# Performance work log

Hardware: AMD Instinct MI355X
Metric: run time of the kernel (lower is better)

Reference implementation:

```python
import math
import jax
import jax.numpy as jnp
from jax import lax

D_MODEL = 1024
BATCH = 4
SEQ = 8192
DEPTH = 2

CTX_LEN = 256
GRID_W = 64
RMS_EPS = 1e-6
N_MOD = 6
D_FF = 4 * D_MODEL

RWKV_HEAD = 64
RWKV_W = D_MODEL // 4
RWKV_HEADS = RWKV_W // RWKV_HEAD
DECAY_LORA = 32
AAA_LORA = 32
GATE_LORA = 64
RWKV_COLS = 3 * RWKV_W + DECAY_LORA + AAA_LORA + GATE_LORA
LNX_EPS = 64e-5

GDN_HEAD = 128
GDN_W = D_MODEL // 2
GDN_HEADS = GDN_W // GDN_HEAD
GDN_CONV = 5
GDN_CHUNK = 64
GDN_COLS = 4 * GDN_W + 4 * GDN_HEADS

FNET_CH = 64
FNET_W = D_MODEL - RWKV_W - GDN_W
FNET_GROUPS = FNET_W // FNET_CH

MIX_W = RWKV_W + GDN_W + FNET_W
IN_COLS = RWKV_COLS + GDN_COLS + FNET_W


def rmsnorm(x, g, eps=RMS_EPS):
    xf = x.astype(jnp.float32)
    y = xf * lax.rsqrt(jnp.mean(xf * xf, axis=-1, keepdims=True) + eps)
    return (y * g.astype(jnp.float32)).astype(x.dtype)


def l2norm(x, eps=1e-6):
    xf = x.astype(jnp.float32)
    return xf * lax.rsqrt(jnp.sum(xf * xf, axis=-1, keepdims=True) + eps)


def modulate(h, shift, scale):
    return h * (1 + scale) + shift


def qshift_grid(u, rows):
    b, t, ch = u.shape
    g = u.reshape(b, rows, GRID_W, ch // 4, 4)
    p = jnp.pad(g, ((0, 0), (1, 1), (1, 1), (0, 0), (0, 0)))
    sh = jnp.stack([p[:, 1:-1, :-2, :, 0], p[:, 1:-1, 2:, :, 1],
                    p[:, :-2, 1:-1, :, 2], p[:, 2:, 1:-1, :, 3]], axis=-1)
    return sh.reshape(b, t, ch)


def bishift_seq(u):
    b, t, ch = u.shape
    g = u.reshape(b, t, ch // 2, 2)
    p = jnp.pad(g, ((0, 0), (1, 1), (0, 0), (0, 0)))
    sh = jnp.stack([p[:, :-2, :, 0], p[:, 2:, :, 1]], axis=-1)
    return sh.reshape(b, t, ch)


def dwconv_centred(u, w):
    ch = u.shape[-1]
    kw = w.shape[0]
    return lax.conv_general_dilated(u, w[:, None, :].astype(u.dtype), window_strides=(1,),
                                    padding=[(kw // 2, kw // 2)],
                                    dimension_numbers=('NWC', 'WIO', 'NWC'),
                                    feature_group_count=ch)


def rwkv7_scan(r, w, k, v, kk, a, s0):
    def step(s, inp):
        r_t, w_t, k_t, v_t, kk_t, a_t = inp
        sa = jnp.einsum('bhvk,bhk->bhv', s, kk_t)
        s = (s * w_t[:, :, None, :] - sa[..., None] * (kk_t * a_t)[:, :, None, :]
             + v_t[..., None] * k_t[:, :, None, :])
        return s, jnp.einsum('bhvk,bhk->bhv', s, r_t)
    xs = tuple(jnp.moveaxis(z, 1, 0) for z in (r, w, k, v, kk, a))
    s, o = lax.scan(step, s0, xs)
    return jnp.moveaxis(o, 0, 1), s


def gdn_chunk_scan(q, k, v, g, beta, s0):
    b, t, h, dk = q.shape
    dv = v.shape[-1]
    cs = GDN_CHUNK
    n = t // cs

    def blocks(z):
        z = z.reshape((b, n, cs) + z.shape[2:])
        return jnp.moveaxis(jnp.moveaxis(z, 1, 0), 3, 2)

    qc, kc, vc, bc = blocks(q), blocks(k), blocks(v), blocks(beta)
    gc = jnp.cumsum(blocks(g), axis=-1)
    idx = jnp.arange(cs)
    incl = idx[:, None] >= idx[None, :]
    strict = idx[:, None] > idx[None, :]
    diff = gc[..., :, None] - gc[..., None, :]
    decay = jnp.where(incl, jnp.exp(jnp.where(incl, diff, 0.0)), 0.0)
    kb = kc * bc[..., None]
    lmat = jnp.where(strict, jnp.einsum('nbhik,nbhjk->nbhij', kb, kc) * decay, 0.0)
    amat = lmat + jnp.eye(cs, dtype=lmat.dtype)
    rhs = jnp.concatenate([vc * bc[..., None], kb * jnp.exp(gc)[..., None]], axis=-1)
    sol = lax.linalg.triangular_solve(amat, rhs, left_side=True, lower=True,
                                      unit_diagonal=True)
    uc, wc = sol[..., :dv], sol[..., dv:]
    qk = jnp.einsum('nbhik,nbhjk->nbhij', qc, kc) * decay

    def step(s, inp):
        q_i, k_i, u_i, w_i, g_i, qk_i = inp
        v_new = u_i - jnp.einsum('bhck,bhkv->bhcv', w_i, s)
        o = (jnp.einsum('bhck,bhkv->bhcv', q_i * jnp.exp(g_i)[..., None], s)
             + jnp.einsum('bhij,bhjv->bhiv', qk_i, v_new))
        g_last = g_i[..., -1]
        s = (s * jnp.exp(g_last)[..., None, None]
             + jnp.einsum('bhck,bhcv->bhkv', k_i * jnp.exp(g_last[..., None] - g_i)[..., None], v_new))
        return s, o

    s, o = lax.scan(step, s0, (qc, kc, uc, wc, gc, qk))
    o = jnp.moveaxis(jnp.moveaxis(o, 2, 3), 0, 1).reshape(b, t, h, dv)
    return o, s


def _flip(z, rev):
    return jnp.flip(z, axis=1) if rev else z


def rwkv_mixer(u, shift_fn, s_init, mu, w0, w_up, a0, a_up, g_up, k_k, k_a, r_k, lnx_g, lnx_b):
    b, t, _ = u.shape
    W, H, N = RWKV_W, RWKV_HEADS, RWKV_HEAD
    u = u.astype(jnp.float32)
    u = u + mu * (shift_fn(u) - u)
    r, k, v = u[..., :W], u[..., W:2 * W], u[..., 2 * W:3 * W]
    wd = u[..., 3 * W:3 * W + DECAY_LORA]
    ad = u[..., 3 * W + DECAY_LORA:3 * W + DECAY_LORA + AAA_LORA]
    gd = u[..., 3 * W + DECAY_LORA + AAA_LORA:]
    heads = lambda z: z.reshape(b, t, H, N)
    kk = l2norm(heads(k * k_k), eps=1e-12)
    gate = jax.nn.sigmoid(gd) @ g_up
    rh, vh = heads(r), heads(v)
    outs, bonus, states = [], [], []
    for d in range(2):
        rev = d == 1
        w_log = -jax.nn.softplus(-(w0[d] + jnp.tanh(wd) @ w_up[d])) - 0.5
        dec = jnp.exp(-jnp.exp(w_log))
        a = jax.nn.sigmoid(a0[d] + ad @ a_up[d])
        kd = heads(k * (1 + (a - 1) * k_a))
        o, s = rwkv7_scan(_flip(rh, rev), _flip(heads(dec), rev), _flip(kd, rev),
                          _flip(vh, rev), _flip(kk, rev), _flip(heads(a), rev), s_init[d])
        outs.append(_flip(o, rev))
        states.append(s)
        bonus.append(jnp.sum(rh * kd * r_k, axis=-1, keepdims=True) * vh)
    o = outs[0] + outs[1]
    mean = jnp.mean(o, axis=-1, keepdims=True)
    var = jnp.mean(jnp.square(o - mean), axis=-1, keepdims=True)
    o = ((o - mean) * lax.rsqrt(var + LNX_EPS)).reshape(b, t, W) * lnx_g + lnx_b
    o = (o + (bonus[0] + bonus[1]).reshape(b, t, W)) * gate
    return o, (states[0], states[1])


def gdn_mixer(u, s_init, conv_w, a_log, dt_bias, norm_g):
    b, t, _ = u.shape
    W, H, Dh = GDN_W, GDN_HEADS, GDN_HEAD
    qkv = jax.nn.silu(dwconv_centred(u[..., :3 * W], conv_w)).astype(jnp.float32)
    heads = lambda z: z.reshape(b, t, H, Dh)
    q = l2norm(heads(qkv[..., :W])) * (Dh ** -0.5)
    k = l2norm(heads(qkv[..., W:2 * W]))
    v = heads(qkv[..., 2 * W:])
    z = heads(u[..., 3 * W:4 * W]).astype(jnp.float32)
    sc = u[..., 4 * W:].astype(jnp.float32).reshape(b, t, 4, H)
    outs, states = [], []
    for d in range(2):
        rev = d == 1
        beta = jax.nn.sigmoid(sc[:, :, d])
        gl = -jnp.exp(a_log[d].astype(jnp.float32)) * jax.nn.softplus(sc[:, :, 2 + d] + dt_bias[d])
        o, s = gdn_chunk_scan(_flip(q, rev), _flip(k, rev), _flip(v, rev), _flip(gl, rev),
                              _flip(beta, rev), s_init[d])
        outs.append(_flip(o, rev))
        states.append(s)
    o = rmsnorm(outs[0] + outs[1], norm_g) * jax.nn.silu(z)
    return o.reshape(b, t, W), (states[0], states[1])


def fourier_mixer(u, w_f):
    b, t, _ = u.shape
    g = u.astype(jnp.float32).reshape(b, t, FNET_GROUPS, FNET_CH)
    f = jnp.fft.fft2(g, axes=(1, 3), norm='ortho').real
    return jnp.einsum('btgc,gcd->btgd', f, w_f).reshape(b, t, FNET_W)


def sq_relu_mlp(h, w1, w2):
    a = jax.nn.relu(h @ w1)
    return (a * a) @ w2


def setup_inputs(seed: int = 0) -> dict:
    key = jax.random.key(seed)
    ks = jax.random.split(key, 32)
    f32 = jnp.float32
    L, D = DEPTH, D_MODEL

    def nrm(i, shape, scale):
        return jax.random.normal(ks[i], shape, f32) * scale

    def uni(i, shape, lo, hi):
        return jax.random.uniform(ks[i], shape, f32, lo, hi)

    dt = jnp.exp(uni(23, (L, 2, GDN_HEADS), math.log(1e-3), math.log(1e-1)))
    return {
        'x': nrm(0, (BATCH, SEQ, D), 1.0),
        'c': nrm(1, (BATCH, D), 1.0),
        'ctx': nrm(2, (BATCH, CTX_LEN, D), 1.0),
        'c_ctx': nrm(3, (D,), 1.0),
        'norm1_g': 1.0 + nrm(4, (L, D), 0.02),
        'norm2_g': 1.0 + nrm(5, (L, D), 0.02),
        'w_mod': nrm(6, (L, D, N_MOD * D), 0.5 * D ** -0.5),
        'b_mod': nrm(7, (L, N_MOD * D), 0.02),
        'w_in': nrm(8, (L, D, IN_COLS), D ** -0.5),
        'w_out': nrm(9, (L, MIX_W, D), MIX_W ** -0.5),
        'rk_mu': uni(10, (L, RWKV_COLS), 0.0, 1.0),
        'rk_w0': uni(11, (L, 2, RWKV_W), -6.0, -0.5),
        'rk_w_up': nrm(12, (L, 2, DECAY_LORA, RWKV_W), 0.5 * DECAY_LORA ** -0.5),
        'rk_a0': nrm(13, (L, 2, RWKV_W), 0.1),
        'rk_a_up': nrm(14, (L, 2, AAA_LORA, RWKV_W), 0.5 * AAA_LORA ** -0.5),
        'rk_g_up': nrm(15, (L, GATE_LORA, RWKV_W), GATE_LORA ** -0.5),
        'rk_k_k': 0.85 + nrm(16, (L, RWKV_W), 0.02),
        'rk_k_a': 1.0 + nrm(17, (L, RWKV_W), 0.02),
        'rk_r_k': nrm(18, (L, RWKV_HEADS, RWKV_HEAD), 0.1),
        'rk_lnx_g': 1.0 + nrm(19, (L, RWKV_W), 0.02),
        'rk_lnx_b': nrm(20, (L, RWKV_W), 0.02),
        'gd_conv_w': nrm(21, (L, GDN_CONV, 3 * GDN_W), GDN_CONV ** -0.5),
        'gd_a_log': jnp.log(uni(22, (L, 2, GDN_HEADS), 1.0, 16.0)),
        'gd_dt_bias': dt + jnp.log(-jnp.expm1(-dt)),
        'gd_norm_g': 1.0 + nrm(24, (L, GDN_HEAD), 0.02),
        'fn_w': nrm(25, (L, FNET_GROUPS, FNET_CH, FNET_CH), FNET_CH ** -0.5),
        'mlp_w1': nrm(26, (L, D, D_FF), D ** -0.5),
        'mlp_w2': nrm(27, (L, D_FF, D), D_FF ** -0.5),
        'final_g': 1.0 + nrm(28, (D,), 0.02),
    }


def reference(x, c, ctx, c_ctx, norm1_g, norm2_g, w_mod, b_mod, w_in, w_out,
              rk_mu, rk_w0, rk_w_up, rk_a0, rk_a_up, rk_g_up, rk_k_k, rk_k_a, rk_r_k,
              rk_lnx_g, rk_lnx_b, gd_conv_w, gd_a_log, gd_dt_bias, gd_norm_g, fn_w,
              mlp_w1, mlp_w2, final_g):
    b = x.shape[0]
    rows = x.shape[1] // GRID_W
    grid_shift = lambda u: qshift_grid(u, rows)
    r_end = RWKV_COLS
    g_end = RWKV_COLS + GDN_COLS
    zero_r = jnp.zeros((b, RWKV_HEADS, RWKV_HEAD, RWKV_HEAD), jnp.float32)
    zero_g = jnp.zeros((b, GDN_HEADS, GDN_HEAD, GDN_HEAD), jnp.float32)
    xl, xc = x, ctx
    for l in range(DEPTH):
        last = l == DEPTH - 1
        m = (jax.nn.silu(c) @ w_mod[l] + b_mod[l]).reshape(b, N_MOD, 1, D_MODEL)
        mc = (jax.nn.silu(c_ctx) @ w_mod[l] + b_mod[l]).reshape(N_MOD, D_MODEL)
        rk = (rk_mu[l], rk_w0[l], rk_w_up[l], rk_a0[l], rk_a_up[l], rk_g_up[l],
              rk_k_k[l], rk_k_a[l], rk_r_k[l], rk_lnx_g[l], rk_lnx_b[l])
# ... rest of the reference not shown
```

## Files before the change

kernel.hip:

```cpp
#include <hip/hip_runtime.h>
#include <hip/hip_cooperative_groups.h>
#include <cstdio>
#include <cstdint>
namespace cg = cooperative_groups;
namespace pg8 {
#define PG8_LAS __attribute__((address_space(3)))
typedef unsigned short bf16_t;
typedef short bf16x8 __attribute__((ext_vector_type(8)));
typedef float f32x4 __attribute__((ext_vector_type(4)));
typedef unsigned u32x4 __attribute__((ext_vector_type(4)));
constexpr int BM = 256, BK = 64, HALF = 128, HTB = HALF * BK * 2  , STAGE_BYTES = 8 * HTB, NXCD = 8, WGM = 8;

__host__ __device__ __forceinline__ int lds_byte(int r, int c) { const int st = (r >> 4) * 2 + (c >> 5), rr = r & 15, cc = c & 31, ob = rr * 64 + cc * 2; return st * 1024 + (ob ^ (((ob >> 9) & 1) << 5)); }
__host__ __device__ __forceinline__ void stage_rc(int b, int& R, int& C) { const int st = b / 1024, sb = b % 1024, swz = sb ^ (((sb >> 9) & 1) << 5); R = (st >> 1) * 16 + swz / 64; C = (st & 1) * 32 + (swz % 64) / 2; }
__host__ __device__ __forceinline__ int perm32(int rho) { const int n = rho >> 4, i = rho & 15; return 8 * (i >> 2) + 4 * n + (i & 3); }

struct Unit { int pm, pn; };
struct Gemm { const bf16_t* A; const bf16_t* Bt; int M, N, K; };

struct StaticOrder {
    int nM, nN, nwg, G, c;
    __host__ __device__ void init(int M, int N, int G_, int c_) { nM = M / BM; nN = N / BM; nwg = nM * nN; G = G_; c = c_; }
    __host__ __device__ bool next(int i, Unit& u) const {
        const long L = (long)i * G + c; if (L >= nwg) return false;
// ... 19 lines not shown
            for (int m = 0; m < 4; ++m) { bf16_t* rowp = O + (size_t)(row0 + ai * HALF + m * 16) * ldc + col0;
#pragma unroll
                for (int bj = 0; bj < 2; ++bj) { f32x4 v0 = acc[ai][bj][m][0], v1 = acc[ai][bj][m][1];
                    if (ACT == 1) {
#pragma unroll
                        for (int e = 0; e < 4; ++e) { float a = v0[e] > 0.f ? v0[e] : 0.f; v0[e] = a * a; float b = v1[e] > 0.f ? v1[e] : 0.f; v1[e] = b * b; } }
                    u32x4 w; w.x = cvt_pk_bf16(v0[0], v0[1]); w.y = cvt_pk_bf16(v0[2], v0[3]); w.z = cvt_pk_bf16(v1[0], v1[1]); w.w = cvt_pk_bf16(v1[2], v1[3]);
                    *(u32x4*)(rowp + bj * HALF) = w; } }
    }
};
struct EpiResid {
    static constexpr bool PERM = true, AFTER_DRAIN = false;
    const float* rin_lat; const float* rin_ctx; float* rout_lat; float* rout_ctx; const float* gate;
    __device__ __forceinline__ void operator()(const f32x4 (&acc)[2][2][4][2], const Unit& u, int wr, int wc, int fr, int fq) const {
        const bool lat = u.pm < 128; const int bb = lat ? (u.pm >> 5) : 4;
        const int rbase = (lat ? u.pm * 256 : (u.pm - 128) * 256) + wr * 64 + fr;
        const float* rin = lat ? rin_lat : rin_ctx; float* rout = lat ? rout_lat : rout_ctx;
        const int col0 = u.pn * BM + wc * 32 + 8 * fq;
        const float* gv = gate + bb * 6144 + col0;
        f32x4 g[2][2];
#pragma unroll
        for (int bj = 0; bj < 2; ++bj)
#pragma unroll
            for (int n = 0; n < 2; ++n) g[bj][n] = *(const f32x4*)(gv + bj * HALF + 4 * n);
#pragma unroll
        for (int ai = 0; ai < 2; ++ai)
#pragma unroll
            for (int m = 0; m < 4; ++m) { const size_t ro = (size_t)(rbase + ai * HALF + m * 16) * 1024 + col0;
#pragma unroll
                for (int bj = 0; bj < 2; ++bj) {
                    const f32x4 x0 = *(const f32x4*)(rin + ro + bj * HALF), x1 = *(const f32x4*)(rin + ro + bj * HALF + 4);
                    *(f32x4*)(rout + ro + bj * HALF) = x0 + g[bj][0] * acc[ai][bj][m][0];
                    *(f32x4*)(rout + ro + bj * HALF + 4) = x1 + g[bj][1] * acc[ai][bj][m][1]; } }
    }
};
template <class Epi, class Sched, bool ALIGN_EPI = false, bool SP2 = false>
__device__ __forceinline__ void gemm_phase(PG8_LAS unsigned char* lds, const Gemm g, const Sched& S, const Epi& E) {
    int tid_l = threadIdx.x; asm volatile("" : "+v"(tid_l));
    const int tid = tid_l, wid = __builtin_amdgcn_readfirstlane(tid >> 6), lane = tid & 63, wr = wid >> 2, wc = wid & 3, fr = lane & 15, fq = lane >> 4;
    const int K = g.K, nt = K / BK;
    unsigned voffA[2], voffB[2];
#pragma unroll
    for (int i = 0; i < 2; ++i) { int R, C; stage_rc(tid * 16 + i * 8192, R, C); const int Rb = Epi::PERM ? ((R & ~31) + perm32(R & 31)) : R;
        voffA[i] = (unsigned)(R * K + C) * 2u; voffB[i] = (unsigned)(Rb * K + C) * 2u; }
    const size_t kstep = (size_t)(BK * 2);
    const size_t hstep = (size_t)HALF * K * 2;
    const size_t tstep = 2 * hstep;
    const unsigned ldsw = (unsigned)wid * 1024u;
    const int aoff = lds_byte(wr * 64 + fr, fq * 8), boff = lds_byte(wc * 32 + fr, fq * 8);
#define PG8_SA(b, h) (((b) * 2 + (h)) * HTB)
#define PG8_SB(b, h) ((4 + (b) * 2 + (h)) * HTB)
#define PG8_STAGE(bufoff, gbase, voff) do { _Pragma("unroll") for (int _i = 0; _i < 2; ++_i) \
        __builtin_amdgcn_global_load_lds((const unsigned*)((const char*)(gbase) + (voff)[_i]), (PG8_LAS unsigned*)(lds + (bufoff) + ldsw + _i * 8192), 16, 0, 0); } while (0)
#define PG8_LDA(dst, b, h) do { _Pragma("unroll") for (int m = 0; m < 4; ++m) _Pragma("unroll") for (int k = 0; k < 2; ++k) dst[m][k] = *(const PG8_LAS bf16x8*)(lds + PG8_SA(b, h) + aoff + m * 2048 + k * 1024); } while (0)
#define PG8_LDB(dst, b, h) do { _Pragma("unroll") for (int n = 0; n < 2; ++n) _Pragma("unroll") for (int k = 0; k < 2; ++k) dst[n][k] = *(const PG8_LAS bf16x8*)(lds + PG8_SB(b, h) + boff + n * 2048 + k * 1024); } while (0)
#define PG8_MMA(ai, bj, At, Bt) do { __builtin_amdgcn_s_setprio(1); _Pragma("unroll") for (int m = 0; m < 4; ++m) _Pragma("unroll") for (int n = 0; n < 2; ++n) _Pragma("unroll") for (int k = 0; k < 2; ++k) \
        acc[ai][bj][m][n] = __builtin_amdgcn_mfma_f32_16x16x32_bf16(Bt[n][k], At[m][k], acc[ai][bj][m][n], 0, 0, 0); __builtin_amdgcn_s_setprio(0); } while (0)
#define PG8_WAIT_V(n) asm volatile("s_waitcnt vmcnt(" #n ")" ::: "memory")
#define PG8_WAIT_L(n) asm volatile("s_waitcnt lgkmcnt(" #n ")" ::: "memory")
#define PG8_BAR __builtin_amdgcn_s_barrier()
#define PG8_SCHED __builtin_amdgcn_sched_barrier(0)
    Unit cur, nxt; int ui = 0;
    if (!S.next(0, cur)) return;
    f32x4 acc[2][2][4][2];
#pragma unroll
    for (int a = 0; a < 2; ++a)
// ... 85 lines not shown
#undef PG8_BAR
#undef PG8_SCHED
}
}
typedef unsigned short bf16_t;
typedef short bf16x8 __attribute__((ext_vector_type(8)));
typedef float f32x4 __attribute__((ext_vector_type(4)));
constexpr int NB = 4, T = 8192, TC = 256, D = 1024, DFF = 4096;
constexpr int ML = NB * T, MC = NB * TC, M = ML + MC;
constexpr int LDU = 3584;
constexpr int NPLAIN = 2960, WIN_N = 3216;
constexpr int C_GQ = 896, C_GK = 1408, C_GV = 1920, C_GZ = 2432, C_GS = 2944, C_FZ = 2960;
constexpr size_t MiB = 1u << 20;
constexpr size_t WS_MOD = MiB / 2;
constexpr size_t WS_BC = 3 * MiB / 4;
constexpr size_t WS_WIN = 2 * MiB;
constexpr size_t WS_WOUT = 16 * MiB;
constexpr size_t WS_W1 = 20 * MiB;
constexpr size_t WS_W2 = 36 * MiB;
constexpr size_t WS_XC = 52 * MiB;
constexpr size_t WS_HN = 56 * MiB;
constexpr size_t WS_MID = 56 * MiB;
constexpr size_t WS_OR = 88 * MiB;
constexpr size_t WS_U = 122 * MiB;
constexpr size_t WS_OG = 353 * MiB;
constexpr size_t WS_Y = 419 * MiB;
constexpr size_t WS_H = 122 * MiB;
constexpr size_t WS_END = 485 * MiB;
constexpr size_t WS_BARW = 0;
constexpr int LDS_XB = 159680;
constexpr size_t WS_SBR = 485 * MiB;
constexpr size_t WS_SBG = 487 * MiB;
constexpr size_t WS_END2 = 495 * MiB;
constexpr int LDS_BYTES = 159744;
constexpr int NPH = 18;

struct Prm { const float* in[29]; float* out; unsigned char* ws; int ph_lo, ph_hi; };

__device__ __forceinline__ bf16_t f2bf(float f) { const __bf16 b = (__bf16)f; return __builtin_bit_cast(unsigned short, b); }
__device__ __forceinline__ float bf2f(bf16_t h) { return __uint_as_float(((unsigned)h) << 16); }
__device__ __forceinline__ unsigned pk2(float lo, float hi) { return pg8::cvt_pk_bf16(lo, hi); }
__device__ __forceinline__ float bfe(const uint4& q, int e) { const unsigned w = (e < 2) ? q.x : (e < 4) ? q.y : (e < 6) ? q.z : q.w; return (e & 1) ? __uint_as_float(w & 0xffff0000u) : __uint_as_float(w << 16); }
__device__ __forceinline__ uint4 pack8(const float* v) { uint4 o; o.x = pk2(v[0], v[1]); o.y = pk2(v[2], v[3]); o.z = pk2(v[4], v[5]); o.w = pk2(v[6], v[7]); return o; }
__device__ __forceinline__ float wave_sum(float v) {
#pragma unroll
    for (int o = 1; o < 64; o <<= 1) v += __shfl_xor(v, o);
    return v;
}
__device__ __forceinline__ float fexp(float x) { return __expf(x); }
__device__ __forceinline__ float frcp(float x) { return __builtin_amdgcn_rcpf(x); }
__device__ __forceinline__ float sigmoidf_(float x) { return frcp(1.f + fexp(-x)); }
__device__ __forceinline__ float softplusf_(float z) { const float e = fexp(z); return z > 20.f ? z : (e < 1e-3f ? e * (1.f - 0.5f * e) : __logf(1.f + e)); }
__device__ __forceinline__ float ftanh(float x) { return 1.f - 2.f * frcp(1.f + fexp(2.f * x)); }
__device__ __forceinline__ float siluf_(float x) { return x * frcp(1.f + fexp(-x)); }
__device__ __forceinline__ float shx1(float v) { return __int_as_float(__builtin_amdgcn_ds_swizzle(__float_as_int(v), 0x041F)); }
__device__ __forceinline__ float shx2(float v) { return __int_as_float(__builtin_amdgcn_ds_swizzle(__float_as_int(v), 0x081F)); }
__device__ __forceinline__ float shx4(float v) { return __int_as_float(__builtin_amdgcn_ds_swizzle(__float_as_int(v), 0x101F)); }
typedef unsigned long long u64_t;
__device__ __forceinline__ void st_gran(u64_t* g, unsigned epoch, float v) { __hip_atomic_store(g, ((u64_t)epoch << 32) | (u64_t)__float_as_uint(v), __ATOMIC_RELAXED, __HIP_MEMORY_SCOPE_AGENT); }
template <int N>
__device__ __forceinline__ void recv_gran(const u64_t* g, unsigned epoch, float (&out)[N]) {
    unsigned spins = 0;
    for (;;) { bool ok = true;
#pragma unroll
        for (int k = 0; k < N; ++k) { const u64_t x = __hip_atomic_load(g + k * 512, __ATOMIC_RELAXED, __HIP_MEMORY_SCOPE_AGENT); out[k] = __uint_as_float((unsigned)x); ok = ok && ((unsigned)(x >> 32) == epoch); }
        if (ok || ++spins > (1u << 20)) break; __builtin_amdgcn_s_sleep(2); }
// ... 123 lines not shown
        } else {
            const int f = it - 192; const int l = f >> 7, g = (f >> 5) & 3, part = (f >> 4) & 1, kc = f & 15;
            float* PP = (float*)lds; float* WCH = PP + 64 * 65; float* WF = WCH + 64 * 65; float* TB = WF + 64 * 65;
            for (int e = tid; e < 4096; e += 512) { const int r = e >> 6, c = e & 63;
                WF[r * 65 + c] = p.in[25][((size_t)(l * 4 + g) * 64 + r) * 64 + c];
                WCH[r * 65 + c] = p.in[8][((size_t)l * 1024 + kc * 64 + r) * WIN_N + NPLAIN + g * 64 + c]; }
            if (tid < 64) { float s, c; sincospif((float)tid / 32.f, &s, &c); TB[tid] = 0.125f * (part ? -s : c); }
            __syncthreads();
            { const int c = tid >> 3, d0 = (tid & 7) * 8; float acc[8];
#pragma unroll
              for (int e = 0; e < 8; ++e) acc[e] = 0.f;
              for (int c2 = 0; c2 < 64; ++c2) { const float tb = TB[(c * c2) & 63];
#pragma unroll
                  for (int e = 0; e < 8; ++e) acc[e] += tb * WF[c2 * 65 + d0 + e]; }
#pragma unroll
              for (int e = 0; e < 8; ++e) PP[c * 65 + d0 + e] = acc[e]; }
            __syncthreads();
            { const int d = tid >> 3, ko = tid & 7; float acc[8];
#pragma unroll
              for (int e = 0; e < 8; ++e) acc[e] = 0.f;
              for (int c = 0; c < 64; ++c) { const float pv = PP[c * 65 + d];
#pragma unroll
                  for (int e = 0; e < 8; ++e) acc[e] += WCH[(ko * 8 + e) * 65 + c] * pv; }
              bf16_t* wt = (bf16_t*)(ws + WS_WIN) + ((size_t)l * LDU + C_FZ + part * 256 + g * 64 + d) * 1024 + kc * 64 + ko * 8;
              *(uint4*)wt = pack8(acc); }
            __syncthreads();
        }
    }
    { const int gt = bid * 512 + tid, NG = G * 512; const uint4 z = {0u, 0u, 0u, 0u};
      for (int e = gt; e < 2 * 112 * 128; e += NG) { const int l = e / (112 * 128), r = e % (112 * 128);
          *(uint4*)((bf16_t*)(ws + WS_WIN) + ((size_t)l * LDU + 3472) * 1024 + (size_t)r * 8) = z; } }
    if (bid == 0) { const uint4 z = {0u, 0u, 0u, 0u}; for (int e = tid; e < 16384 / 16; e += 512) *(uint4*)(ws + WS_BARW + (size_t)e * 16) = z; }
    { const int gt = bid * 512 + tid, NG = G * 512; const uint4 z = {0u, 0u, 0u, 0u};
      for (int e = gt; e < (int)((WS_END2 - WS_SBR) / 16); e += NG) *(uint4*)(ws + WS_SBR + (size_t)e * 16) = z; }
    float* scr = (float*)(lds + wave * 8448);
    const int gw = bid * 8 + wave, NGW = G * 8;
    for (int it = gw; it < 2 * 6096; it += NGW) {
        const int l = it / 6096; int r = it % 6096;
        if (r < 1488) { transpose_item(p.in[8] + (size_t)l * 1024 * WIN_N, 1024, WIN_N, NPLAIN, (bf16_t*)(ws + WS_WIN) + (size_t)l * LDU * 1024, scr, r, lane); continue; } r -= 1488;
        if (r < 512) { transpose_item(p.in[9] + (size_t)l * 1024 * 1024, 1024, 1024, 1024, (bf16_t*)(ws + WS_WOUT) + (size_t)l * 1024 * 1024, scr, r, lane); continue; } r -= 512;
        if (r < 2048) { transpose_item(p.in[26] + (size_t)l * 1024 * 4096, 1024, 4096, 4096, (bf16_t*)(ws + WS_W1) + (size_t)l * 4096 * 1024, scr, r, lane); continue; } r -= 2048;
        transpose_item(p.in[27] + (size_t)l * 4096 * 1024, 4096, 1024, 1024, (bf16_t*)(ws + WS_W2) + (size_t)l * 1024 * 4096, scr, r, lane);
    }
    __syncthreads();
}

__device__ __forceinline__ void norm_phase(const Prm& p, int l, int mode, int tid, int G) {
    const int wave = tid >> 6, lane = tid & 63; const int gw = blockIdx.x * 8 + wave, NGW = G * 8;
    const int nrows = (mode == 2 || (mode == 1 && l == 1)) ? ML : M;
    const float* gvec = mode == 2 ? p.in[28] : (mode == 1 ? p.in[5] + l * 1024 : p.in[4] + l * 1024);
    const float* modb = (const float*)(p.ws + WS_MOD) + (size_t)l * 5 * 6144;
    bf16_t* HN = (bf16_t*)(p.ws + WS_HN);
    const bool first = (l == 0 && mode == 0);
    for (int row = gw; row < nrows; row += NGW) {
        const bool lat = row < ML; const int bb = lat ? (row >> 13) : 4;
        const float* src = lat ? ((first ? p.in[0] : p.out) + (size_t)row * 1024) : ((first ? p.in[2] : (const float*)(p.ws + WS_XC)) + (size_t)(row - ML) * 1024);
        f32x4 v[4]; float ss = 0.f;
#pragma unroll
        for (int j = 0; j < 4; ++j) { v[j] = *(const f32x4*)(src + j * 256 + lane * 4); ss += (v[j][0] * v[j][0] + v[j][1] * v[j][1]) + (v[j][2] * v[j][2] + v[j][3] * v[j][3]); }
        const float rinv = rsqrtf(wave_sum(ss) * (1.f / 1024.f) + 1e-6f);
        if (mode == 2) {
#pragma unroll
            for (int j = 0; j < 4; ++j) { const f32x4 g = *(const f32x4*)(gvec + j * 256 + lane * 4); *(f32x4*)(p.out + (size_t)row * 1024 + j * 256 + lane * 4) = v[j] * rinv * g; }
        } else {
            const float* sh = modb + bb * 6144 + (mode ? 3 : 0) * 1024; const float* sc = modb + bb * 6144 + (mode ? 4 : 1) * 1024;
#pragma unroll
            for (int j = 0; j < 4; ++j) { const int c = j * 256 + lane * 4; const f32x4 g = *(const f32x4*)(gvec + c), s1 = *(const f32x4*)(sh + c), s2 = *(const f32x4*)(sc + c);
                const f32x4 y = (v[j] * rinv * g) * (s2 + 1.f) + s1;
                uint2 o; o.x = pk2(y[0], y[1]); o.y = pk2(y[2], y[3]); *(uint2*)(HN + (size_t)row * 1024 + c) = o; }
        }
    }
}

__device__ __forceinline__ void lerp8(const bf16_t* U, size_t row, int col, bool isctx, int t, const float* mu, float* out) {
    const bf16_t* bp = U + row * LDU + col;
    const uint4 own = *(const uint4*)bp; const uint4 z = {0u, 0u, 0u, 0u};
    uint4 n0, n1, n2, n3;
// ... 494 lines not shown
    const int bid = blockIdx.x; const int ntile = (l == 0) ? M / 64 : ML / 64;
    if (bid < ntile) { bf16_t* GUPt = (bf16_t*)lds;
        for (int e = tid; e < 64 * 256; e += 512) { const int q = e >> 8, c = e & 255; GUPt[c * 72 + q] = f2bf(p.in[15][((size_t)l * 64 + q) * 256 + c]); }
        __syncthreads();
#ifdef PROBE_RPOST
        for (int rp = 0; rp < PROBE_RPOST; ++rp)
#endif
        for (int tile = bid; tile < ntile; tile += G) rwkv_post_tile(p, l, tile, lds, tid); }
#ifdef PROBE_GPOST
    for (int rp = 0; rp < PROBE_GPOST; ++rp)
#endif
    for (int tile = bid; tile < ntile; tile += G) gdn_post_tile(p, l, tile, tid);
    __syncthreads();
    if (bid < 512) { bf16_t* A2 = (bf16_t*)lds;
        for (int e = tid; e < 128 * 128; e += 512) { const int f2 = e >> 7, t2 = e & 127; const int m = (f2 * t2) & 127; const float s = __builtin_amdgcn_sinf((float)m * (1.f / 128.f)), c = __builtin_amdgcn_cosf((float)m * (1.f / 128.f));
            A2[f2 * 264 + t2] = f2bf(c); A2[f2 * 264 + 128 + t2] = f2bf(s); }
        __syncthreads();
        for (int it = bid; it < 512; it += G) fft2_item(p, it, lds, tid); }
    if (l == 0 && bid >= G - 64) fftc_item(p, bid - (G - 64), lds, tid);
}

#ifndef PHMASK
#define PHMASK 0x3ffff
#endif
#define PH_IN(k) (((PHMASK >> (k)) & 1) && lo <= (k) && (k) < hi)
#ifndef DUPMASK
#define DUPMASK 0
#endif
#define PH_REP(k) for (int rep_ = 0; rep_ <= ((DUPMASK >> (k)) & 1); ++rep_)
#define PH_SYNC(k) do { if (PH_IN(k) && PH_IN((k) + 1)) { if ((k) == 0) grid.sync(); else xcd_barrier(xbar); } } while (0)
template <int L>
__device__ __forceinline__ void layer_phases(const Prm& p, cg::grid_group& grid, const XcdBarrier& xbar, unsigned char* lds, int lo, int hi) {
    constexpr int l = L; constexpr int base = 1 + 8 * L;
    if (PH_IN(base + 0)) PH_REP(base + 0) { int tid = threadIdx.x; asm volatile("" : "+v"(tid)); norm_phase(p, l, 0, tid, gridDim.x); }
    PH_SYNC(base + 0);
    if (PH_IN(base + 1)) PH_REP(base + 1) { unsigned char* ws = p.ws; const int G = gridDim.x, bid = blockIdx.x;
        pg8::Gemm g{(const bf16_t*)(ws + WS_HN), (const bf16_t*)(ws + WS_WIN) + (size_t)l * LDU * 1024, M, LDU, 1024}; pg8::StaticOrder S; S.init(M, LDU, G, bid);
        pg8::EpiBf16<0> E{(bf16_t*)(ws + WS_U), LDU};
        pg8::gemm_phase<pg8::EpiBf16<0>, pg8::StaticOrder, true, true>((PG8_LAS unsigned char*)lds, g, S, E); }
    PH_SYNC(base + 1);
    if (PH_IN(base + 2)) PH_REP(base + 2) { int tid = threadIdx.x; asm volatile("" : "+v"(tid)); const int G = gridDim.x, bid = blockIdx.x;
        if (G >= 256) { if (bid < 128) rwkv_scan(p, l, bid >> 2, bid & 3, 4, lds, tid); else if (bid < 256) gdn_scan(p, l, (bid - 128) >> 2, bid & 3, 4, lds, tid);
            if (bid < 128) for (int it = bid; it < 512; it += 128) fft1_item(p, it, lds, tid); }
        else { if (bid < 32) rwkv_scan(p, l, bid, 0, 1, lds, tid); else if (bid < 64) gdn_scan(p, l, bid - 32, 0, 1, lds, tid);
            else for (int it = bid - 64; it < 512; it += G - 64) fft1_item(p, it, lds, tid); } }
    PH_SYNC(base + 2);
    if (PH_IN(base + 3)) PH_REP(base + 3) { int tid = threadIdx.x; asm volatile("" : "+v"(tid)); post_phase(p, l, lds, tid, gridDim.x); }
    PH_SYNC(base + 3);
    if (PH_IN(base + 4)) PH_REP(base + 4) { unsigned char* ws = p.ws; const int G = gridDim.x, bid = blockIdx.x; const float* modl = (const float*)(ws + WS_MOD) + (size_t)l * 5 * 6144;
        constexpr int Mg = (l == 0) ? M : ML;
        pg8::Gemm g{(const bf16_t*)(ws + WS_Y), (const bf16_t*)(ws + WS_WOUT) + (size_t)l * 1024 * 1024, Mg, 1024, 1024}; pg8::StaticOrder S; S.init(Mg, 1024, G, bid);
        pg8::EpiResid E{l == 0 ? p.in[0] : p.out, l == 0 ? p.in[2] : (const float*)(ws + WS_XC), p.out, (float*)(ws + WS_XC), modl + 2 * 1024};
        pg8::gemm_phase<pg8::EpiResid, pg8::StaticOrder, true, true>((PG8_LAS unsigned char*)lds, g, S, E); }
    PH_SYNC(base + 4);
    if (PH_IN(base + 5)) PH_REP(base + 5) { int tid = threadIdx.x; asm volatile("" : "+v"(tid)); norm_phase(p, l, 1, tid, gridDim.x); }
    PH_SYNC(base + 5);
    if (PH_IN(base + 6)) PH_REP(base + 6) { unsigned char* ws = p.ws; const int G = gridDim.x, bid = blockIdx.x; constexpr int Mg = (l == 0) ? M : ML;
        pg8::Gemm g{(const bf16_t*)(ws + WS_HN), (const bf16_t*)(ws + WS_W1) + (size_t)l * 4096 * 1024, Mg, DFF, 1024}; pg8::StaticOrder S; S.init(Mg, DFF, G, bid);
        pg8::EpiBf16<1> E{(bf16_t*)(ws + WS_H), DFF};
        pg8::gemm_phase<pg8::EpiBf16<1>, pg8::StaticOrder, true, true>((PG8_LAS unsigned char*)lds, g, S, E); }
    PH_SYNC(base + 6);
    if (PH_IN(base + 7)) PH_REP(base + 7) { unsigned char* ws = p.ws; const int G = gridDim.x, bid = blockIdx.x; const float* modl = (const float*)(ws + WS_MOD) + (size_t)l * 5 * 6144; constexpr int Mg = (l == 0) ? M : ML;
        pg8::Gemm g{(const bf16_t*)(ws + WS_H), (const bf16_t*)(ws + WS_W2) + (size_t)l * 1024 * 4096, Mg, 1024, DFF}; pg8::StaticOrder S; S.init(Mg, 1024, G, bid);
        pg8::EpiResid E{p.out, (const float*)(ws + WS_XC), p.out, (float*)(ws + WS_XC), modl + 5 * 1024};
        pg8::gemm_phase<pg8::EpiResid, pg8::StaticOrder, true, true>((PG8_LAS unsigned char*)lds, g, S, E); }
    PH_SYNC(base + 7);
}
__global__ void __launch_bounds__(512, 2) mega_fwd(Prm p) {
    extern __shared__ __attribute__((aligned(16))) unsigned char lds[];
    cg::grid_group grid = cg::this_grid();
    const int lo = p.ph_lo, hi = p.ph_hi;
    if (threadIdx.x < 2) ((volatile LAS unsigned*)((LAS unsigned char*)lds + LDS_XB))[threadIdx.x] = 0u;
    __syncthreads();
#ifdef EXTRA_SYNCS
    for (int es = 0; es < EXTRA_SYNCS; ++es) grid.sync();
#endif
    if (PH_IN(0)) PH_REP(0) { int tid = threadIdx.x; asm volatile("" : "+v"(tid)); prep_phase(p, lds, tid, gridDim.x); }
    if (PH_IN(0) && PH_IN(1)) grid.sync();
    const XcdBarrier xbar = xcd_barrier_post((unsigned*)(p.ws + WS_BARW), (volatile LAS unsigned*)((LAS unsigned char*)lds + LDS_XB));
    layer_phases<0>(p, grid, xbar, lds, lo, hi);
    layer_phases<1>(p, grid, xbar, lds, lo, hi);
    if (PH_IN(NPH - 1)) { int tid = threadIdx.x; asm volatile("" : "+v"(tid)); norm_phase(p, 1, 2, tid, gridDim.x); }
}

#ifndef MK_SPLIT
#define MK_SPLIT 0
#endif
extern "C" void kernel_launch(void* const* d_in, const int* in_sizes, int n_in, void* d_out, int out_size, void* d_ws, size_t ws_size, hipStream_t stream) {
    static int grid = 0;
    if (grid == 0) {
        int dev = 0, cus = 0, per_cu = 0;
        if (n_in != 29 || out_size != ML * D || ws_size < WS_END2) { fprintf(stderr, "kernel_launch: unexpected problem shape (n_in %d out %d ws %zu)\n", n_in, out_size, ws_size); grid = -1; return; }
        hipGetDevice(&dev); hipDeviceGetAttribute(&cus, hipDeviceAttributeMultiprocessorCount, dev);
        if (hipFuncSetAttribute((const void*)mega_fwd, hipFuncAttributeMaxDynamicSharedMemorySize, LDS_BYTES) != hipSuccess) { fprintf(stderr, "kernel_launch: hipFuncSetAttribute failed\n"); grid = -1; return; }
        if (hipOccupancyMaxActiveBlocksPerMultiprocessor(&per_cu, (const void*)mega_fwd, 512, LDS_BYTES) != hipSuccess || per_cu < 1) { fprintf(stderr, "kernel_launch: occupancy query says %d blocks per CU\n", per_cu); grid = -1; return; }
        grid = cus * 1;
        if (grid > 256) grid = 256;
        if (grid < 128) { fprintf(stderr, "kernel_launch: needs >= 128 CUs\n"); grid = -1; return; }
    }
    if (grid < 0) return;
    Prm prm{};
    for (int i = 0; i < 29; ++i) prm.in[i] = (const float*)d_in[i];
    prm.out = (float*)d_out; prm.ws = (unsigned char*)d_ws;
#if MK_SPLIT
    for (int ph = 0; ph < NPH; ++ph) { prm.ph_lo = ph; prm.ph_hi = ph + 1; void* args[] = {&prm};
        hipError_t e = hipLaunchCooperativeKernel((const void*)mega_fwd, dim3(grid), dim3(512), args, LDS_BYTES, stream);
        if (e != hipSuccess) { fprintf(stderr, "kernel_launch: launch failed: %s\n", hipGetErrorString(e)); break; } }
#else
    prm.ph_lo = 0; prm.ph_hi = NPH; void* args[] = {&prm};
    hipError_t e = hipLaunchCooperativeKernel((const void*)mega_fwd, dim3(grid), dim3(512), args, LDS_BYTES, stream);
    if (e != hipSuccess) fprintf(stderr, "kernel_launch: cooperative launch failed: %s (grid %d)\n", hipGetErrorString(e), grid);
#endif
}
```

Baseline: 3.802 ms.

## Fuse RMSNorm and modulation into residual GEMM epilogues, dropping norm phases

The residual-add epilogue now also writes the bf16 input for the next GEMM: it multiplies by the norm gain times (1+scale) and atomically accumulates per-row sum of squares. The next GEMM applies the deferred rsqrt per row and adds a precomputed shift-times-weight bias. This removes the standalone norm phases and their grid syncs for later layers and the MLP. It adds atomics, an extra workspace region, bias precomputation in the first phase, and bf16 rounding of the unnormalised activations.

```diff
diff --git a/kernel.hip b/kernel.hip
--- a/kernel.hip
+++ b/kernel.hip
@@ -75,6 +75,64 @@
                     const f32x4 x0 = *(const f32x4*)(rin + ro + bj * HALF), x1 = *(const f32x4*)(rin + ro + bj * HALF + 4);
                     *(f32x4*)(rout + ro + bj * HALF) = x0 + g[bj][0] * acc[ai][bj][m][0];
                     *(f32x4*)(rout + ro + bj * HALF + 4) = x1 + g[bj][1] * acc[ai][bj][m][1]; } }
+    }
+};
+struct EpiResidN {
+    static constexpr bool PERM = true, AFTER_DRAIN = false;
+    const float* rin_lat; const float* rin_ctx; float* rout_lat; float* rout_ctx; const float* gate;
+    bf16_t* XB; float* SS; const float* gvec; const float* scn;
+    __device__ __forceinline__ void operator()(const f32x4 (&acc)[2][2][4][2], const Unit& u, int wr, int wc, int fr, int fq) const {
+        const bool lat = u.pm < 128; const int bb = lat ? (u.pm >> 5) : 4;
+        const int rbase = (lat ? u.pm * 256 : (u.pm - 128) * 256) + wr * 64 + fr; const int grow = u.pm * 256 + wr * 64 + fr;
+        const float* rin = lat ? rin_lat : rin_ctx; float* rout = lat ? rout_lat : rout_ctx;
+        const int col0 = u.pn * BM + wc * 32 + 8 * fq;
+        const float* gv = gate + bb * 6144 + col0;
+        f32x4 g[2][2], gs[2][2];
+#pragma unroll
+        for (int bj = 0; bj < 2; ++bj)
+#pragma unroll
+            for (int n = 0; n < 2; ++n) { g[bj][n] = *(const f32x4*)(gv + bj * HALF + 4 * n);
+                gs[bj][n] = *(const f32x4*)(gvec + col0 + bj * HALF + 4 * n) * (*(const f32x4*)(scn + bb * 6144 + col0 + bj * HALF + 4 * n) + 1.f); }
+#pragma unroll
+        for (int ai = 0; ai < 2; ++ai)
+#pragma unroll
+            for (int m = 0; m < 4; ++m) { const size_t ro = (size_t)(rbase + ai * HALF + m * 16) * 1024 + col0; bf16_t* xb = XB + (size_t)(grow + ai * HALF + m * 16) * 1024 + col0; float ssq = 0.f;
+#pragma unroll
+                for (int bj = 0; bj < 2; ++bj) {
+                    const f32x4 x0 = *(const f32x4*)(rin + ro + bj * HALF), x1 = *(const f32x4*)(rin + ro + bj * HALF + 4);
+                    const f32x4 o0 = x0 + g[bj][0] * acc[ai][bj][m][0], o1 = x1 + g[bj][1] * acc[ai][bj][m][1];
+                    *(f32x4*)(rout + ro + bj * HALF) = o0; *(f32x4*)(rout + ro + bj * HALF + 4) = o1;
+                    ssq += (o0[0] * o0[0] + o0[1] * o0[1]) + (o0[2] * o0[2] + o0[3] * o0[3]) + (o1[0] * o1[0] + o1[1] * o1[1]) + (o1[2] * o1[2] + o1[3] * o1[3]);
+                    const f32x4 y0 = o0 * gs[bj][0], y1 = o1 * gs[bj][1];
+                    u32x4 w; w.x = cvt_pk_bf16(y0[0], y0[1]); w.y = cvt_pk_bf16(y0[2], y0[3]); w.z = cvt_pk_bf16(y1[0], y1[1]); w.w = cvt_pk_bf16(y1[2], y1[3]);
+                    *(u32x4*)(xb + bj * HALF) = w; }
+                ssq += __shfl_xor(ssq, 16); ssq += __shfl_xor(ssq, 32);
+                if (fq == 0) __hip_atomic_fetch_add(SS + grow + ai * HALF + m * 16, ssq, __ATOMIC_RELAXED, __HIP_MEMORY_SCOPE_AGENT); }
+    }
+};
+template <int ACT  > struct EpiBf16RS {
+    static constexpr bool PERM = true, AFTER_DRAIN = false;
+    bf16_t* O; int ldc; const float* SS; const float* bias; int ldb;
+    __device__ __forceinline__ void operator()(const f32x4 (&acc)[2][2][4][2], const Unit& u, int wr, int wc, int fr, int fq) const {
+        const int row0 = u.pm * BM + wr * 64 + fr; const int col0 = u.pn * BM + wc * 32 + 8 * fq; const int bb = u.pm < 128 ? (u.pm >> 5) : 4;
+        const float* bp = bias + (size_t)bb * ldb + col0;
+        f32x4 bv[2][2];
+#pragma unroll
+        for (int bj = 0; bj < 2; ++bj)
+#pragma unroll
+            for (int n = 0; n < 2; ++n) bv[bj][n] = *(const f32x4*)(bp + bj * HALF + 4 * n);
+#pragma unroll
+        for (int ai = 0; ai < 2; ++ai)
+#pragma unroll
+            for (int m = 0; m < 4; ++m) { const int r = row0 + ai * HALF + m * 16; const float rinv = __builtin_amdgcn_rsqf(SS[r] * (1.f / 1024.f) + 1e-6f);
+                bf16_t* rowp = O + (size_t)r * ldc + col0;
+#pragma unroll
+                for (int bj = 0; bj < 2; ++bj) { f32x4 v0 = acc[ai][bj][m][0] * rinv + bv[bj][0], v1 = acc[ai][bj][m][1] * rinv + bv[bj][1];
+                    if (ACT == 1) {
+#pragma unroll
+                        for (int e = 0; e < 4; ++e) { float a = v0[e] > 0.f ? v0[e] : 0.f; v0[e] = a * a; float b = v1[e] > 0.f ? v1[e] : 0.f; v1[e] = b * b; } }
+                    u32x4 w; w.x = cvt_pk_bf16(v0[0], v0[1]); w.y = cvt_pk_bf16(v0[2], v0[3]); w.z = cvt_pk_bf16(v1[0], v1[1]); w.w = cvt_pk_bf16(v1[2], v1[3]);
+                    *(u32x4*)(rowp + bj * HALF) = w; } }
     }
 };
 template <class Epi, class Sched, bool ALIGN_EPI = false, bool SP2 = false>
@@ -226,6 +284,10 @@
 constexpr size_t WS_SBR = 485 * MiB;
 constexpr size_t WS_SBG = 487 * MiB;
 constexpr size_t WS_END2 = 495 * MiB;
+constexpr size_t WS_SS = 495 * MiB;
+constexpr size_t WS_ZEND = 496 * MiB;
+constexpr size_t WS_BIAS = 496 * MiB;
+constexpr size_t WS_END3 = 497 * MiB;
 constexpr int LDS_BYTES = 159744;
 constexpr int NPH = 18;
 
@@ -415,7 +477,7 @@
           *(uint4*)((bf16_t*)(ws + WS_WIN) + ((size_t)l * LDU + 3472) * 1024 + (size_t)r * 8) = z; } }
     if (bid == 0) { const uint4 z = {0u, 0u, 0u, 0u}; for (int e = tid; e < 16384 / 16; e += 512) *(uint4*)(ws + WS_BARW + (size_t)e * 16) = z; }
     { const int gt = bid * 512 + tid, NG = G * 512; const uint4 z = {0u, 0u, 0u, 0u};
-      for (int e = gt; e < (int)((WS_END2 - WS_SBR) / 16); e += NG) *(uint4*)(ws + WS_SBR + (size_t)e * 16) = z; }
+      for (int e = gt; e < (int)((WS_ZEND - WS_SBR) / 16); e += NG) *(uint4*)(ws + WS_SBR + (size_t)e * 16) = z; }
     float* scr = (float*)(lds + wave * 8448);
     const int gw = bid * 8 + wave, NGW = G * 8;
     for (int it = gw; it < 2 * 6096; it += NGW) {
@@ -426,6 +488,27 @@
         transpose_item(p.in[27] + (size_t)l * 4096 * 1024, 4096, 1024, 1024, (bf16_t*)(ws + WS_W2) + (size_t)l * 1024 * 4096, scr, r, lane);
     }
     __syncthreads();
+}
+
+__device__ __forceinline__ void bias_items(const Prm& p, int tid, int G) {
+    const int wave = tid >> 6, lane = tid & 63; const int gw = blockIdx.x * 8 + wave, NGW = G * 8;
+    float* BI = (float*)(p.ws + WS_BIAS);
+    for (int it = gw; it < 3584 + 4096 + 4096; it += NGW) {
+        int s, n; if (it < 3584) { s = 0; n = it; } else if (it < 3584 + 4096) { s = 1; n = it - 3584; } else { s = 2; n = it - 3584 - 4096; }
+        const int l = (s == 1) ? 0 : 1; const int slot = (s == 0) ? 0 : 3; const int N = (s == 0) ? 3584 : 4096;
+        const bf16_t* wt = (s == 0) ? (const bf16_t*)(p.ws + WS_WIN) + ((size_t)LDU + n) * 1024 : (const bf16_t*)(p.ws + WS_W1) + ((size_t)l * 4096 + n) * 1024;
+        float* out = BI + (s == 0 ? 0 : (s == 1 ? 5 * 3584 : 5 * 3584 + 5 * 4096));
+        const float* modl = (const float*)(p.ws + WS_MOD) + (size_t)l * 5 * 6144 + slot * 1024;
+        const uint4 w0 = *(const uint4*)(wt + lane * 16), w1 = *(const uint4*)(wt + lane * 16 + 8);
+        float wv[16];
+#pragma unroll
+        for (int e = 0; e < 8; ++e) { wv[e] = bfe(w0, e); wv[8 + e] = bfe(w1, e); }
+#pragma unroll
+        for (int bb = 0; bb < 5; ++bb) { const float* sh = modl + bb * 6144 + lane * 16; float a = 0.f;
+#pragma unroll
+            for (int e4 = 0; e4 < 4; ++e4) { const f32x4 sv = *(const f32x4*)(sh + e4 * 4); a += (sv[0] * wv[e4 * 4] + sv[1] * wv[e4 * 4 + 1]) + (sv[2] * wv[e4 * 4 + 2] + sv[3] * wv[e4 * 4 + 3]); }
+            a = wave_sum(a); if (lane == 0) out[(size_t)bb * N + n] = a; }
+    }
 }
 
 __device__ __forceinline__ void norm_phase(const Prm& p, int l, int mode, int tid, int G) {
@@ -986,12 +1069,14 @@
 template <int L>
 __device__ __forceinline__ void layer_phases(const Prm& p, cg::grid_group& grid, const XcdBarrier& xbar, unsigned char* lds, int lo, int hi) {
     constexpr int l = L; constexpr int base = 1 + 8 * L;
-    if (PH_IN(base + 0)) PH_REP(base + 0) { int tid = threadIdx.x; asm volatile("" : "+v"(tid)); norm_phase(p, l, 0, tid, gridDim.x); }
-    PH_SYNC(base + 0);
+    if (L == 0) { if (PH_IN(base + 0)) PH_REP(base + 0) { int tid = threadIdx.x; asm volatile("" : "+v"(tid)); norm_phase(p, l, 0, tid, gridDim.x); bias_items(p, tid, gridDim.x); }
+        PH_SYNC(base + 0); }
     if (PH_IN(base + 1)) PH_REP(base + 1) { unsigned char* ws = p.ws; const int G = gridDim.x, bid = blockIdx.x;
         pg8::Gemm g{(const bf16_t*)(ws + WS_HN), (const bf16_t*)(ws + WS_WIN) + (size_t)l * LDU * 1024, M, LDU, 1024}; pg8::StaticOrder S; S.init(M, LDU, G, bid);
-        pg8::EpiBf16<0> E{(bf16_t*)(ws + WS_U), LDU};
-        pg8::gemm_phase<pg8::EpiBf16<0>, pg8::StaticOrder, true, true>((PG8_LAS unsigned char*)lds, g, S, E); }
+        if (L == 0) { pg8::EpiBf16<0> E{(bf16_t*)(ws + WS_U), LDU};
+            pg8::gemm_phase<pg8::EpiBf16<0>, pg8::StaticOrder, true, true>((PG8_LAS unsigned char*)lds, g, S, E); }
+        else { pg8::EpiBf16RS<0> E{(bf16_t*)(ws + WS_U), LDU, (const float*)(ws + WS_SS) + 2 * M, (const float*)(ws + WS_BIAS), 3584};
+            pg8::gemm_phase<pg8::EpiBf16RS<0>, pg8::StaticOrder, true, true>((PG8_LAS unsigned char*)lds, g, S, E); } }
     PH_SYNC(base + 1);
     if (PH_IN(base + 2)) PH_REP(base + 2) { int tid = threadIdx.x; asm volatile("" : "+v"(tid)); const int G = gridDim.x, bid = blockIdx.x;
         if (G >= 256) { if (bid < 128) rwkv_scan(p, l, bid >> 2, bid & 3, 4, lds, tid); else if (bid < 256) gdn_scan(p, l, (bid - 128) >> 2, bid & 3, 4, lds, tid);
@@ -1004,20 +1089,22 @@
     if (PH_IN(base + 4)) PH_REP(base + 4) { unsigned char* ws = p.ws; const int G = gridDim.x, bid = blockIdx.x; const float* modl = (const float*)(ws + WS_MOD) + (size_t)l * 5 * 6144;
         constexpr int Mg = (l == 0) ? M : ML;
         pg8::Gemm g{(const bf16_t*)(ws + WS_Y), (const bf16_t*)(ws + WS_WOUT) + (size_t)l * 1024 * 1024, Mg, 1024, 1024}; pg8::StaticOrder S; S.init(Mg, 1024, G, bid);
-        pg8::EpiResid E{l == 0 ? p.in[0] : p.out, l == 0 ? p.in[2] : (const float*)(ws + WS_XC), p.out, (float*)(ws + WS_XC), modl + 2 * 1024};
-        pg8::gemm_phase<pg8::EpiResid, pg8::StaticOrder, true, true>((PG8_LAS unsigned char*)lds, g, S, E); }
+        pg8::EpiResidN E{l == 0 ? p.in[0] : p.out, l == 0 ? p.in[2] : (const float*)(ws + WS_XC), p.out, (float*)(ws + WS_XC), modl + 2 * 1024,
+                         (bf16_t*)(ws + WS_HN), (float*)(ws + WS_SS) + l * M, p.in[5] + l * 1024, modl + 4 * 1024};
+        pg8::gemm_phase<pg8::EpiResidN, pg8::StaticOrder, true, true>((PG8_LAS unsigned char*)lds, g, S, E); }
     PH_SYNC(base + 4);
-    if (PH_IN(base + 5)) PH_REP(base + 5) { int tid = threadIdx.x; asm volatile("" : "+v"(tid)); norm_phase(p, l, 1, tid, gridDim.x); }
-    PH_SYNC(base + 5);
     if (PH_IN(base + 6)) PH_REP(base + 6) { unsigned char* ws = p.ws; const int G = gridDim.x, bid = blockIdx.x; constexpr int Mg = (l == 0) ? M : ML;
         pg8::Gemm g{(const bf16_t*)(ws + WS_HN), (const bf16_t*)(ws + WS_W1) + (size_t)l * 4096 * 1024, Mg, DFF, 1024}; pg8::StaticOrder S; S.init(Mg, DFF, G, bid);
-        pg8::EpiBf16<1> E{(bf16_t*)(ws + WS_H), DFF};
-        pg8::gemm_phase<pg8::EpiBf16<1>, pg8::StaticOrder, true, true>((PG8_LAS unsigned char*)lds, g, S, E); }
+        pg8::EpiBf16RS<1> E{(bf16_t*)(ws + WS_H), DFF, (const float*)(ws + WS_SS) + l * M, (const float*)(ws + WS_BIAS) + 5 * 3584 + l * 5 * 4096, 4096};
+        pg8::gemm_phase<pg8::EpiBf16RS<1>, pg8::StaticOrder, true, true>((PG8_LAS unsigned char*)lds, g, S, E); }
     PH_SYNC(base + 6);
     if (PH_IN(base + 7)) PH_REP(base + 7) { unsigned char* ws = p.ws; const int G = gridDim.x, bid = blockIdx.x; const float* modl = (const float*)(ws + WS_MOD) + (size_t)l * 5 * 6144; constexpr int Mg = (l == 0) ? M : ML;
         pg8::Gemm g{(const bf16_t*)(ws + WS_H), (const bf16_t*)(ws + WS_W2) + (size_t)l * 1024 * 4096, Mg, 1024, DFF}; pg8::StaticOrder S; S.init(Mg, 1024, G, bid);
-        pg8::EpiResid E{p.out, (const float*)(ws + WS_XC), p.out, (float*)(ws + WS_XC), modl + 5 * 1024};
-        pg8::gemm_phase<pg8::EpiResid, pg8::StaticOrder, true, true>((PG8_LAS unsigned char*)lds, g, S, E); }
+        if (L == 0) { const float* modn = (const float*)(ws + WS_MOD) + (size_t)5 * 6144;
+            pg8::EpiResidN E{p.out, (const float*)(ws + WS_XC), p.out, (float*)(ws + WS_XC), modl + 5 * 1024, (bf16_t*)(ws + WS_HN), (float*)(ws + WS_SS) + 2 * M, p.in[4] + 1024, modn + 1 * 1024};
+            pg8::gemm_phase<pg8::EpiResidN, pg8::StaticOrder, true, true>((PG8_LAS unsigned char*)lds, g, S, E); }
+        else { pg8::EpiResid E{p.out, (const float*)(ws + WS_XC), p.out, (float*)(ws + WS_XC), modl + 5 * 1024};
+            pg8::gemm_phase<pg8::EpiResid, pg8::StaticOrder, true, true>((PG8_LAS unsigned char*)lds, g, S, E); } }
     PH_SYNC(base + 7);
 }
 __global__ void __launch_bounds__(512, 2) mega_fwd(Prm p) {
@@ -1044,7 +1131,7 @@
     static int grid = 0;
     if (grid == 0) {
         int dev = 0, cus = 0, per_cu = 0;
-        if (n_in != 29 || out_size != ML * D || ws_size < WS_END2) { fprintf(stderr, "kernel_launch: unexpected problem shape (n_in %d out %d ws %zu)\n", n_in, out_size, ws_size); grid = -1; return; }
+        if (n_in != 29 || out_size != ML * D || ws_size < WS_END3) { fprintf(stderr, "kernel_launch: unexpected problem shape (n_in %d out %d ws %zu)\n", n_in, out_size, ws_size); grid = -1; return; }
         hipGetDevice(&dev); hipDeviceGetAttribute(&cus, hipDeviceAttributeMultiprocessorCount, dev);
         if (hipFuncSetAttribute((const void*)mega_fwd, hipFuncAttributeMaxDynamicSharedMemorySize, LDS_BYTES) != hipSuccess) { fprintf(stderr, "kernel_launch: hipFuncSetAttribute failed\n"); grid = -1; return; }
         if (hipOccupancyMaxActiveBlocksPerMultiprocessor(&per_cu, (const void*)mega_fwd, 512, LDS_BYTES) != hipSuccess || per_cu < 1) { fprintf(stderr, "kernel_launch: occupancy query says %d blocks per CU\n", per_cu); grid = -1; return; }
```

New measurement: 3.752 ms. Within noise of the previous version (-1.3%).
